# Kernel optimization log

Measured on AMD Instinct MI355X. Metric: run time of the kernel, lower is better.

## Reference

```python
"""One inference step of a hybrid streaming encoder (Hymba-style parallel head groups).

Each layer: x -> RMSNorm(pre) -> ONE combined input projection whose columns are split into
  RG-LRU group  : x-path (D_RG) -> causal depthwise conv (width 4) -> RG-LRU scan;  SiLU gate path (D_RG)
  Conformer group: GLU value+gate (2*D_CV) -> causal depthwise conv (width 31) -> LayerNorm -> swish
                   -> pointwise projection;  SiLU gate path (D_CV)
-> concat of gated branch outputs (D_MIX) -> ONE output projection -> RMSNorm(post) -> residual add.
16 learned meta tokens are prepended to the new (prompt) streams and dropped from y_prompt.

Inputs:
  x_prompt       (BATCH, SEQ, D_MODEL)
  x_sample       (DEC_BATCH, DEC_SEQ, D_MODEL)
  state_rg_h     (DEPTH, DEC_BATCH, D_RG)              RG-LRU hidden state
  state_rg_conv  (DEPTH, DEC_BATCH, RG_CONV-1, D_RG)   last 3 inputs of the RG-LRU short conv
  state_cv_conv  (DEPTH, DEC_BATCH, CV_CONV-1, D_CV)   last 30 inputs of the Conformer depthwise conv
  weights (leading DEPTH axis except meta_tokens (N_META, D_MODEL)).
Outputs (tuple):
  y_prompt (BATCH, SEQ, D_MODEL), y_sample (DEC_BATCH, DEC_SEQ, D_MODEL),
  new_rg_h_prompt (DEPTH, BATCH, D_RG), new_rg_conv_prompt (DEPTH, BATCH, RG_CONV-1, D_RG),
  new_cv_conv_prompt (DEPTH, BATCH, CV_CONV-1, D_CV),
  new_rg_h_sample (DEPTH, DEC_BATCH, D_RG), new_rg_conv_sample (DEPTH, DEC_BATCH, RG_CONV-1, D_RG),
  new_cv_conv_sample (DEPTH, DEC_BATCH, CV_CONV-1, D_CV)
"""
import jax, jax.numpy as jnp
from jax import lax

D_MODEL = 1024
BATCH = 16
SEQ = 2048
DEPTH = 1
DEC_BATCH = 32
DEC_SEQ = 32

N_META = 16
D_RG = 1024
N_RG_HEADS = 16
RG_HEAD_DIM = D_RG // N_RG_HEADS
RG_CONV = 4
RG_C = 8.0
D_CV = 1024
CV_CONV = 31
D_MIX = D_RG + D_CV
D_IN = 2 * D_RG + 3 * D_CV
EPS = 1e-6


def rms_norm(x, g):
    xf = x.astype(jnp.float32)
    y = xf * lax.rsqrt(jnp.mean(xf * xf, axis=-1, keepdims=True) + EPS)
    return (y * g.astype(jnp.float32)).astype(x.dtype)


def layer_norm(x, g, b):
    xf = x.astype(jnp.float32)
    mu = jnp.mean(xf, axis=-1, keepdims=True)
    xc = xf - mu
    var = jnp.mean(xc * xc, axis=-1, keepdims=True)
    y = xc * lax.rsqrt(var + EPS) * g.astype(jnp.float32) + b.astype(jnp.float32)
    return y.astype(x.dtype)


def causal_dwconv(x, buf, w, b):
    width = w.shape[0]
    xp = jnp.concatenate([buf.astype(x.dtype), x], axis=1)
    y = lax.conv_general_dilated(
        xp, w[:, None, :].astype(x.dtype), window_strides=(1,), padding='VALID',
        dimension_numbers=('NWC', 'WIO', 'NWC'), feature_group_count=x.shape[-1])
    return y + b.astype(x.dtype), xp[:, xp.shape[1] - (width - 1):]


def rg_lru(x, h0, w_a, b_a, w_x, b_x, lam):
    bsz, t_len, _ = x.shape
    xf = x.astype(jnp.float32)
    xh = xf.reshape(bsz, t_len, N_RG_HEADS, RG_HEAD_DIM)
    r = jax.nn.sigmoid(jnp.einsum('bthi,hij->bthj', xh, w_a.astype(jnp.float32)).reshape(bsz, t_len, D_RG)
                       + b_a.astype(jnp.float32))
    i = jax.nn.sigmoid(jnp.einsum('bthi,hij->bthj', xh, w_x.astype(jnp.float32)).reshape(bsz, t_len, D_RG)
                       + b_x.astype(jnp.float32))
    log_a = -RG_C * r * jax.nn.softplus(-lam.astype(jnp.float32))
    a = jnp.exp(log_a)
    bx = jnp.sqrt(-jnp.expm1(2.0 * log_a)) * (i * xf)

    def step(h, ab):
        a_t, b_t = ab
        h = a_t * h + b_t
        return h, h

    h_last, hs = lax.scan(step, h0.astype(jnp.float32), (a.swapaxes(0, 1), bx.swapaxes(0, 1)))
    return hs.swapaxes(0, 1).astype(x.dtype), h_last.astype(h0.dtype)


def hybrid_layer(x, rg_buf, rg_h, cv_buf, pre_g, w_in, rg_cw, rg_cb, rg_wa, rg_ba, rg_wx, rg_bx, rg_lam,
                 cv_cw, cv_cb, cv_lg, cv_lb, cv_w2, cv_b2, w_out, post_g):
    xn = rms_norm(x, pre_g)
    u = jnp.einsum('btd,de->bte', xn, w_in.astype(x.dtype))
    xr, gr, cv_v, cv_g, gc = jnp.split(u, [D_RG, 2 * D_RG, 2 * D_RG + D_CV, 2 * D_RG + 2 * D_CV], axis=-1)
    xr, rg_buf_new = causal_dwconv(xr, rg_buf, rg_cw, rg_cb)
    hr, rg_h_new = rg_lru(xr, rg_h, rg_wa, rg_ba, rg_wx, rg_bx, rg_lam)
    y_r = hr * jax.nn.silu(gr)
    v = cv_v * jax.nn.sigmoid(cv_g)
    v, cv_buf_new = causal_dwconv(v, cv_buf, cv_cw, cv_cb)
    v = jax.nn.silu(layer_norm(v, cv_lg, cv_lb))
    y_c = (jnp.einsum('btc,ce->bte', v, cv_w2.astype(x.dtype)) + cv_b2.astype(x.dtype)) * jax.nn.silu(gc)
    y = jnp.einsum('btm,md->btd', jnp.concatenate([y_r, y_c], axis=-1), w_out.astype(x.dtype))
    return x + rms_norm(y, post_g), rg_buf_new, rg_h_new, cv_buf_new


def setup_inputs(seed: int = 0) -> dict:
    key = jax.random.key(seed)
    ks = jax.random.split(key, 24)
    f32 = jnp.float32
    nrm = lambda k, s, sc: jax.random.normal(k, s, f32) * sc
    u = jax.random.uniform(ks[12], (DEPTH, D_RG), f32, 0.9, 0.999)
    a0 = u ** (1.0 / RG_C)
    lam = jnp.log(a0) - jnp.log1p(-a0)
    return {
        'x_prompt': nrm(ks[0], (BATCH, SEQ, D_MODEL), 1.0),
        'x_sample': nrm(ks[1], (DEC_BATCH, DEC_SEQ, D_MODEL), 1.0),
        'state_rg_h': nrm(ks[2], (DEPTH, DEC_BATCH, D_RG), 0.5),
        'state_rg_conv': nrm(ks[3], (DEPTH, DEC_BATCH, RG_CONV - 1, D_RG), 1.0),
        'state_cv_conv': nrm(ks[4], (DEPTH, DEC_BATCH, CV_CONV - 1, D_CV), 0.5),
        'meta_tokens': nrm(ks[5], (N_META, D_MODEL), 1.0),
        'pre_norm_g': 1.0 + nrm(ks[6], (DEPTH, D_MODEL), 0.02),
        'w_in': nrm(ks[7], (DEPTH, D_MODEL, D_IN), D_MODEL ** -0.5),
        'rg_conv_w': nrm(ks[8], (DEPTH, RG_CONV, D_RG), RG_CONV ** -0.5),
        'rg_conv_b': nrm(ks[9], (DEPTH, D_RG), 0.02),
        'rg_wa': nrm(ks[10], (DEPTH, N_RG_HEADS, RG_HEAD_DIM, RG_HEAD_DIM), RG_HEAD_DIM ** -0.5),
        'rg_ba': nrm(ks[11], (DEPTH, D_RG), 0.02),
        'rg_wx': nrm(ks[13], (DEPTH, N_RG_HEADS, RG_HEAD_DIM, RG_HEAD_DIM), RG_HEAD_DIM ** -0.5),
        'rg_bx': nrm(ks[14], (DEPTH, D_RG), 0.02),
        'rg_lambda': lam,
        'cv_conv_w': nrm(ks[15], (DEPTH, CV_CONV, D_CV), CV_CONV ** -0.5),
        'cv_conv_b': nrm(ks[16], (DEPTH, D_CV), 0.02),
        'cv_ln_g': 1.0 + nrm(ks[17], (DEPTH, D_CV), 0.02),
        'cv_ln_b': nrm(ks[18], (DEPTH, D_CV), 0.02),
        'cv_w_pw2': nrm(ks[19], (DEPTH, D_CV, D_CV), D_CV ** -0.5),
        'cv_b_pw2': nrm(ks[20], (DEPTH, D_CV), 0.02),
        'w_out': nrm(ks[21], (DEPTH, D_MIX, D_MODEL), D_MIX ** -0.5),
        'post_norm_g': 1.0 + nrm(ks[22], (DEPTH, D_MODEL), 0.02),
    }


def reference(x_prompt, x_sample, state_rg_h, state_rg_conv, state_cv_conv, meta_tokens, pre_norm_g, w_in,
              rg_conv_w, rg_conv_b, rg_wa, rg_ba, rg_wx, rg_bx, rg_lambda, cv_conv_w, cv_conv_b, cv_ln_g,
              cv_ln_b, cv_w_pw2, cv_b_pw2, w_out, post_norm_g):
    bsz = x_prompt.shape[0]
    dt = x_prompt.dtype
    hp = jnp.concatenate([jnp.broadcast_to(meta_tokens.astype(dt)[None], (bsz, N_META, D_MODEL)), x_prompt], axis=1)
    hs = x_sample
    p_rgh, p_rgc, p_cvc, s_rgh, s_rgc, s_cvc = [], [], [], [], [], []
    for l in range(DEPTH):
        w = (pre_norm_g[l], w_in[l], rg_conv_w[l], rg_conv_b[l], rg_wa[l], rg_ba[l], rg_wx[l], rg_bx[l],
             rg_lambda[l], cv_conv_w[l], cv_conv_b[l], cv_ln_g[l], cv_ln_b[l], cv_w_pw2[l], cv_b_pw2[l],
             w_out[l], post_norm_g[l])
        hp, rgc, rgh, cvc = hybrid_layer(
            hp, jnp.zeros((bsz, RG_CONV - 1, D_RG), dt), jnp.zeros((bsz, D_RG), dt),
            jnp.zeros((bsz, CV_CONV - 1, D_CV), dt), *w)
        p_rgh.append(rgh); p_rgc.append(rgc); p_cvc.append(cvc)
        hs, rgc, rgh, cvc = hybrid_layer(hs, state_rg_conv[l], state_rg_h[l], state_cv_conv[l], *w)
        s_rgh.append(rgh); s_rgc.append(rgc); s_cvc.append(cvc)
    y_prompt = hp[:, N_META:]
    y_sample = hs
    return (y_prompt, y_sample, jnp.stack(p_rgh), jnp.stack(p_rgc), jnp.stack(p_cvc),
            jnp.stack(s_rgh), jnp.stack(s_rgc), jnp.stack(s_cvc))
```

## Files before the change

### kernel.hip

```cpp
#include <hip/hip_runtime.h>
#include <hip/hip_cooperative_groups.h>
#include <cstdio>
#include <cstdint>
namespace cg = cooperative_groups;
namespace pg8 {
#define PG8_LAS __attribute__((address_space(3)))
typedef unsigned short bf16_t;
typedef short bf16x8 __attribute__((ext_vector_type(8)));
typedef float f32x4 __attribute__((ext_vector_type(4)));
typedef unsigned u32x4 __attribute__((ext_vector_type(4)));
constexpr int BM = 256, BK = 64, HALF = 128, HTB = HALF * BK * 2  , STAGE_BYTES = 8 * HTB, NXCD = 8, WGM = 8;

__host__ __device__ __forceinline__ int lds_byte(int r, int c) { const int st = (r >> 4) * 2 + (c >> 5), rr = r & 15, cc = c & 31, ob = rr * 64 + cc * 2; return st * 1024 + (ob ^ (((ob >> 9) & 1) << 5)); }
__host__ __device__ __forceinline__ void stage_rc(int b, int& R, int& C) { const int st = b / 1024, sb = b % 1024, swz = sb ^ (((sb >> 9) & 1) << 5); R = (st >> 1) * 16 + swz / 64; C = (st & 1) * 32 + (swz % 64) / 2; }
__host__ __device__ __forceinline__ int perm32(int rho) { const int n = rho >> 4, i = rho & 15; return 8 * (i >> 2) + 4 * n + (i & 3); }

struct Unit { int pm, pn; };
struct Gemm { const bf16_t* A; const bf16_t* Bt; int M, N, K; };

struct StaticOrder {
    int nM, nN, nwg, G, c;
    __host__ __device__ void init(int M, int N, int G_, int c_) { nM = M / BM; nN = N / BM; nwg = nM * nN; G = G_; c = c_; }
    __host__ __device__ bool next(int i, Unit& u) const {
        const long L = (long)i * G + c; if (L >= nwg) return false;
        int wgid = (int)L; { const int q = nwg / NXCD, r = nwg % NXCD, xcd = wgid % NXCD, off = wgid / NXCD; wgid = (xcd < r ? xcd * (q + 1) : r * (q + 1) + (xcd - r) * q) + off; }
        const int nig = WGM * nN, gid = wgid / nig, fm = gid * WGM, gsz = (nM - fm) < WGM ? (nM - fm) : WGM;
        u.pm = fm + ((wgid % nig) % gsz); u.pn = (wgid % nig) / gsz; return true;
    }
    __device__ __forceinline__ void a_ready(const Unit&) const {}
    __device__ __forceinline__ void done(const Unit&) const {}
};

__device__ __forceinline__ unsigned cvt_pk_bf16(float lo, float hi) { unsigned r; asm volatile("v_cvt_pk_bf16_f32 %0, %1, %2" : "=v"(r) : "v"(lo), "v"(hi)); return r; }
template <class Epi, class Sched, bool ALIGN_EPI = false, bool SP2 = false>
__device__ __forceinline__ void gemm_phase(PG8_LAS unsigned char* lds, const Gemm g, const Sched& S, const Epi& E) {
    const int tid = threadIdx.x, wid = __builtin_amdgcn_readfirstlane(tid >> 6), lane = tid & 63, wr = wid >> 2, wc = wid & 3, fr = lane & 15, fq = lane >> 4;
    const int K = g.K, nt = K / BK;
    unsigned voffA[2], voffB[2];
#pragma unroll
    for (int i = 0; i < 2; ++i) { int R, C; stage_rc(tid * 16 + i * 8192, R, C); const int Rb = Epi::PERM ? ((R & ~31) + perm32(R & 31)) : R;
        voffA[i] = (unsigned)(R * K + C) * 2u; voffB[i] = (unsigned)(Rb * K + C) * 2u; }
    const size_t kstep = (size_t)(BK * 2);
    const size_t hstep = (size_t)HALF * K * 2;
    const size_t tstep = 2 * hstep;
    const unsigned ldsw = (unsigned)wid * 1024u;
    const int aoff = lds_byte(wr * 64 + fr, fq * 8), boff = lds_byte(wc * 32 + fr, fq * 8);
#define PG8_SA(b, h) (((b) * 2 + (h)) * HTB)
#define PG8_SB(b, h) ((4 + (b) * 2 + (h)) * HTB)
#define PG8_STAGE(bufoff, gbase, voff) do { _Pragma("unroll") for (int _i = 0; _i < 2; ++_i) \
        __builtin_amdgcn_global_load_lds((const unsigned*)((const char*)(gbase) + (voff)[_i]), (PG8_LAS unsigned*)(lds + (bufoff) + ldsw + _i * 8192), 16, 0, 0); } while (0)
#define PG8_LDA(dst, b, h) do { _Pragma("unroll") for (int m = 0; m < 4; ++m) _Pragma("unroll") for (int k = 0; k < 2; ++k) dst[m][k] = *(const PG8_LAS bf16x8*)(lds + PG8_SA(b, h) + aoff + m * 2048 + k * 1024); } while (0)
#define PG8_LDB(dst, b, h) do { _Pragma("unroll") for (int n = 0; n < 2; ++n) _Pragma("unroll") for (int k = 0; k < 2; ++k) dst[n][k] = *(const PG8_LAS bf16x8*)(lds + PG8_SB(b, h) + boff + n * 2048 + k * 1024); } while (0)
#define PG8_MMA(ai, bj, At, Bt) do { __builtin_amdgcn_s_setprio(1); _Pragma("unroll") for (int m = 0; m < 4; ++m) _Pragma("unroll") for (int n = 0; n < 2; ++n) _Pragma("unroll") for (int k = 0; k < 2; ++k) \
        acc[ai][bj][m][n] = __builtin_amdgcn_mfma_f32_16x16x32_bf16(Bt[n][k], At[m][k], acc[ai][bj][m][n], 0, 0, 0); __builtin_amdgcn_s_setprio(0); } while (0)
#define PG8_WAIT_V(n) asm volatile("s_waitcnt vmcnt(" #n ")" ::: "memory")
#define PG8_WAIT_L(n) asm volatile("s_waitcnt lgkmcnt(" #n ")" ::: "memory")
#define PG8_BAR __builtin_amdgcn_s_barrier()
#define PG8_SCHED __builtin_amdgcn_sched_barrier(0)
    Unit cur, nxt; int ui = 0;
    if (!S.next(0, cur)) return;
    f32x4 acc[2][2][4][2];
#pragma unroll
    for (int a = 0; a < 2; ++a)
#pragma unroll
        for (int b = 0; b < 2; ++b)
#pragma unroll
            for (int m = 0; m < 4; ++m)
#pragma unroll
                for (int n = 0; n < 2; ++n) acc[a][b][m][n] = (f32x4){0.f, 0.f, 0.f, 0.f};
    bf16x8 At[4][2], B0[2][2], B1[2][2];
    const char* cA = (const char*)g.A + (size_t)cur.pm * tstep; const char* cB = (const char*)g.Bt + (size_t)cur.pn * tstep;
    S.a_ready(cur);
    if constexpr (SP2) {
        PG8_STAGE(PG8_SB(0, 0), cB, voffB); PG8_STAGE(PG8_SB(0, 1), cB + hstep, voffB); PG8_STAGE(PG8_SA(0, 0), cA, voffA); PG8_STAGE(PG8_SA(0, 1), cA + hstep, voffA);
        if (wr == 1) PG8_BAR;
        PG8_WAIT_V(2); PG8_BAR;
        PG8_STAGE(PG8_SB(1, 0), cB + kstep, voffB); PG8_STAGE(PG8_SA(1, 0), cA + kstep, voffA); PG8_STAGE(PG8_SB(1, 1), cB + hstep + kstep, voffB);
        PG8_WAIT_V(6); PG8_BAR;
    } else {
        PG8_STAGE(PG8_SB(0, 0), cB, voffB); PG8_STAGE(PG8_SA(0, 0), cA, voffA); PG8_STAGE(PG8_SB(0, 1), cB + hstep, voffB); PG8_STAGE(PG8_SA(0, 1), cA + hstep, voffA);
        if (wr == 1) PG8_BAR;
        PG8_WAIT_V(4); PG8_BAR;
        PG8_STAGE(PG8_SB(1, 0), cB + kstep, voffB); PG8_STAGE(PG8_SA(1, 0), cA + kstep, voffA); PG8_STAGE(PG8_SB(1, 1), cB + hstep + kstep, voffB);
        PG8_WAIT_V(6); PG8_BAR;
    }
    for (;;) {
        const bool has_next = S.next(ui + 1, nxt);
        const char* nA = has_next ? (const char*)g.A + (size_t)nxt.pm * tstep : cA; const char* nB = has_next ? (const char*)g.Bt + (size_t)nxt.pn * tstep : cB;
        for (int t = 0; t < nt; t += 2) {
            const bool last = (t == nt - 2);
            const char* a1 = cA + (size_t)(t + 1) * kstep;
            const char* a2 = last ? nA : cA + (size_t)(t + 2) * kstep; const char* b2 = last ? nB : cB + (size_t)(t + 2) * kstep;
            const char* a3 = a2 + kstep; const char* b3 = b2 + kstep;
            if (last && has_next) S.a_ready(nxt);
            if constexpr (SP2) {
            PG8_LDB(B0, 0, 0); PG8_LDB(B1, 0, 1); PG8_SCHED; PG8_LDA(At, 0, 0); PG8_STAGE(PG8_SA(1, 1), a1 + hstep, voffA);
            PG8_WAIT_V(8); PG8_WAIT_L(0); PG8_BAR; PG8_MMA(0, 0, At, B0); PG8_MMA(0, 1, At, B1); PG8_BAR; PG8_SCHED;
            PG8_LDA(At, 0, 1); PG8_STAGE(PG8_SB(0, 0), b2, voffB); PG8_STAGE(PG8_SB(0, 1), b2 + hstep, voffB); PG8_STAGE(PG8_SA(0, 0), a2, voffA);
            PG8_WAIT_V(8); PG8_WAIT_L(0); PG8_BAR; PG8_MMA(1, 0, At, B0); PG8_MMA(1, 1, At, B1); PG8_BAR; PG8_SCHED;
            PG8_LDB(B0, 1, 0); PG8_LDB(B1, 1, 1); PG8_SCHED; PG8_LDA(At, 1, 0); PG8_STAGE(PG8_SA(0, 1), a2 + hstep, voffA);
            PG8_WAIT_V(8); PG8_WAIT_L(0); PG8_BAR; PG8_MMA(0, 0, At, B0); PG8_MMA(0, 1, At, B1); PG8_BAR; PG8_SCHED;
            PG8_LDA(At, 1, 1); PG8_STAGE(PG8_SB(1, 0), b3, voffB); PG8_STAGE(PG8_SB(1, 1), b3 + hstep, voffB); PG8_STAGE(PG8_SA(1, 0), a3, voffA);
            PG8_WAIT_V(8); PG8_WAIT_L(0); PG8_BAR; PG8_MMA(1, 0, At, B0); PG8_MMA(1, 1, At, B1); PG8_BAR; PG8_SCHED;
            } else {
            PG8_LDB(B0, 0, 0); PG8_SCHED; PG8_LDA(At, 0, 0); PG8_STAGE(PG8_SA(1, 1), a1 + hstep, voffA);
            PG8_WAIT_L(8); PG8_BAR; PG8_WAIT_L(0); PG8_MMA(0, 0, At, B0); PG8_BAR; PG8_SCHED;
            PG8_LDB(B1, 0, 1); PG8_STAGE(PG8_SB(0, 0), b2, voffB);
            PG8_BAR; PG8_WAIT_L(0); PG8_MMA(0, 1, At, B1); PG8_BAR;
            PG8_LDA(At, 0, 1); PG8_STAGE(PG8_SA(0, 0), a2, voffA);
            PG8_BAR; PG8_WAIT_L(0); PG8_MMA(1, 0, At, B0); PG8_BAR; PG8_SCHED;
            PG8_STAGE(PG8_SB(0, 1), b2 + hstep, voffB);
            PG8_WAIT_V(6); PG8_BAR; PG8_MMA(1, 1, At, B1); PG8_BAR;
            PG8_LDB(B0, 1, 0); PG8_SCHED; PG8_LDA(At, 1, 0); PG8_STAGE(PG8_SA(0, 1), a2 + hstep, voffA);
            PG8_WAIT_L(8); PG8_BAR; PG8_WAIT_L(0); PG8_MMA(0, 0, At, B0); PG8_BAR; PG8_SCHED;
            PG8_LDB(B1, 1, 1); PG8_STAGE(PG8_SB(1, 0), b3, voffB);
            PG8_BAR; PG8_WAIT_L(0); PG8_MMA(0, 1, At, B1); PG8_BAR;
            PG8_LDA(At, 1, 1); PG8_STAGE(PG8_SA(1, 0), a3, voffA);
            PG8_BAR; PG8_WAIT_L(0); PG8_MMA(1, 0, At, B0); PG8_BAR; PG8_SCHED;
            PG8_STAGE(PG8_SB(1, 1), b3 + hstep, voffB);
            PG8_WAIT_V(6); PG8_BAR; PG8_MMA(1, 1, At, B1); PG8_BAR;
            }
        }
        if constexpr (ALIGN_EPI) { if (wr == 0) PG8_BAR; }
        if constexpr (!Epi::AFTER_DRAIN) { E(acc, cur, wr, wc, fr, fq); S.done(cur); }
        if (!has_next) break;
#pragma unroll
        for (int a = 0; a < 2; ++a)
#pragma unroll
            for (int b = 0; b < 2; ++b)
#pragma unroll
                for (int m = 0; m < 4; ++m)
#pragma unroll
                    for (int n = 0; n < 2; ++n) acc[a][b][m][n] = (f32x4){0.f, 0.f, 0.f, 0.f};
        cur = nxt; cA = nA; cB = nB; ++ui;
        if constexpr (ALIGN_EPI) { if (wr == 1) PG8_BAR; }
    }
    PG8_WAIT_V(0);
    if constexpr (!ALIGN_EPI) { if (wr == 0) PG8_BAR; }
    PG8_BAR;
    if constexpr (Epi::AFTER_DRAIN) { E.fused(acc, cur, wr, wc, fr, fq, lds, wid, lane); S.done(cur); }
#undef PG8_SA
#undef PG8_SB
#undef PG8_STAGE
#undef PG8_LDA
#undef PG8_LDB
#undef PG8_MMA
#undef PG8_WAIT_V
#undef PG8_WAIT_L
#undef PG8_BAR
#undef PG8_SCHED
}
}

#ifndef PG8_SP2
#define PG8_SP2 true
#endif
#ifndef PG8_ALIGN
#define PG8_ALIGN true
#endif

constexpr int DM = 1024, NB = 16, SEQ = 2048, NMETA = 16, TP = SEQ + NMETA;
constexpr int DB = 32, DS = 32;
constexpr int MP = NB * TP, MS = DB * DS, M = MP + MS;
constexpr int DIN = 5120, DMIX = 2048;
constexpr int NSEQ = NB + DB;
constexpr float EPS = 1e-6f;
static_assert(M % 256 == 0, "M tiles");

constexpr size_t MiB = 1u << 20;
constexpr size_t ACT = (size_t)M * 1024 * 2;
constexpr size_t WS_WIN = 1 * MiB, WS_W2 = 11 * MiB, WS_WOUT = 13 * MiB;
constexpr size_t WS_XN = 20 * MiB;
constexpr size_t WS_XR = WS_XN + ACT, WS_GR = WS_XR + ACT, WS_V = WS_GR + ACT, WS_GC = WS_V + ACT, WS_YCAT = WS_GC + ACT;
constexpr size_t WS_END = WS_YCAT + 2 * ACT;
constexpr size_t WS_Y = WS_XR;

constexpr size_t O_YP = 0, O_YS = (size_t)NB * SEQ * DM, O_RGH_P = O_YS + (size_t)MS * DM, O_RGC_P = O_RGH_P + NB * 1024,
                 O_CVC_P = O_RGC_P + NB * 3 * 1024, O_RGH_S = O_CVC_P + NB * 30 * 1024, O_RGC_S = O_RGH_S + DB * 1024,
                 O_CVC_S = O_RGC_S + DB * 3 * 1024, O_END = O_CVC_S + DB * 30 * 1024;

constexpr int LDS_BYTES = 147456;

#define GAS __attribute__((address_space(1)))
#define LAS __attribute__((address_space(3)))
typedef unsigned short bf16;
typedef unsigned v4u __attribute__((ext_vector_type(4)));
typedef unsigned v2u __attribute__((ext_vector_type(2)));
typedef float f32x4 __attribute__((ext_vector_type(4)));
typedef float f32x2 __attribute__((ext_vector_type(2)));
typedef short bf16x8 __attribute__((ext_vector_type(8)));
#define LDS_WAIT() asm volatile("s_waitcnt lgkmcnt(0)" ::: "memory")

__device__ __forceinline__ unsigned pk2(float lo, float hi) { return pg8::cvt_pk_bf16(lo, hi); }
__device__ __forceinline__ float bflo(unsigned u) { return __builtin_bit_cast(float, u << 16); }
__device__ __forceinline__ float bfhi(unsigned u) { return __builtin_bit_cast(float, u & 0xffff0000u); }
__device__ __forceinline__ float fsigmoid(float x) { return __builtin_amdgcn_rcpf(1.0f + __builtin_amdgcn_exp2f(-1.4426950408889634f * x)); }
__device__ __forceinline__ float fsilu(float x) { return x * fsigmoid(x); }
__device__ __forceinline__ float wave_sum(float v) {
#pragma unroll
    for (int o = 1; o < 64; o <<= 1) v += __shfl_xor(v, o);
    return v;
}

struct Args { const float* in[23]; float* out; unsigned char* ws; int ph_lo, ph_hi; };

struct Epi1 {
    static constexpr bool PERM = true, AFTER_DRAIN = false;
    bf16 *XR, *GR, *V, *GC;
    __device__ __forceinline__ void operator()(const pg8::f32x4 (&acc)[2][2][4][2], const pg8::Unit& u, int wr, int wc, int fr, int fq) const {
        const int row0 = u.pm * 256 + wr * 64 + fr; const int pn = u.pn;
        if (pn >= 8 && pn < 16) {
            const int col0 = 128 * (pn - 8) + wc * 32 + 8 * fq;
#pragma unroll
            for (int ai = 0; ai < 2; ++ai)
#pragma unroll
                for (int m = 0; m < 4; ++m) {
                    float o[8];
#pragma unroll
                    for (int n = 0; n < 2; ++n)
#pragma unroll
                        for (int e = 0; e < 4; ++e) o[4 * n + e] = acc[ai][0][m][n][e] * fsigmoid(acc[ai][1][m][n][e]);
                    v4u w; w.x = pk2(o[0], o[1]); w.y = pk2(o[2], o[3]); w.z = pk2(o[4], o[5]); w.w = pk2(o[6], o[7]);
                    *(v4u*)(V + (size_t)(row0 + ai * 128 + m * 16) * 1024 + col0) = w;
                }
        } else {
            bf16* base; int colt; bool act;
            if (pn < 4) { base = XR; colt = pn * 256; act = false; }
            else if (pn < 8) { base = GR; colt = (pn - 4) * 256; act = true; }
            else { base = GC; colt = (pn - 16) * 256; act = true; }
            const int col0 = colt + wc * 32 + 8 * fq;
#pragma unroll
            for (int ai = 0; ai < 2; ++ai)
#pragma unroll
                for (int m = 0; m < 4; ++m) {
                    bf16* rowp = base + (size_t)(row0 + ai * 128 + m * 16) * 1024 + col0;
#pragma unroll
                    for (int bj = 0; bj < 2; ++bj) {
                        float o[8];
#pragma unroll
                        for (int n = 0; n < 2; ++n)
#pragma unroll
                            for (int e = 0; e < 4; ++e) { const float x = acc[ai][bj][m][n][e]; o[4 * n + e] = act ? fsilu(x) : x; }
                        v4u w; w.x = pk2(o[0], o[1]); w.y = pk2(o[2], o[3]); w.z = pk2(o[4], o[5]); w.w = pk2(o[6], o[7]);
                        *(v4u*)(rowp + bj * 128) = w;
                    }
                }
        }
    }
};
struct Epi2 {
    static constexpr bool PERM = true, AFTER_DRAIN = false;
    bf16* YCAT; const bf16* GC; const float* bias;
    __device__ __forceinline__ void operator()(const pg8::f32x4 (&acc)[2][2][4][2], const pg8::Unit& u, int wr, int wc, int fr, int fq) const {
        const int row0 = u.pm * 256 + wr * 64 + fr, col0 = u.pn * 256 + wc * 32 + 8 * fq;
        f32x4 bv[2][2];
#pragma unroll
        for (int bj = 0; bj < 2; ++bj)
#pragma unroll
            for (int n = 0; n < 2; ++n) bv[bj][n] = *(const f32x4*)(bias + col0 + bj * 128 + 4 * n);
#pragma unroll
        for (int ai = 0; ai < 2; ++ai)
#pragma unroll
            for (int m = 0; m < 4; ++m) {
                const size_t r = (size_t)(row0 + ai * 128 + m * 16);
#pragma unroll
                for (int bj = 0; bj < 2; ++bj) {
                    const v4u g = *(const v4u*)(GC + r * 1024 + col0 + bj * 128);
                    const f32x4 v0 = acc[ai][bj][m][0] + bv[bj][0], v1 = acc[ai][bj][m][1] + bv[bj][1];
                    v4u w; w.x = pk2(v0[0] * bflo(g.x), v0[1] * bfhi(g.x)); w.y = pk2(v0[2] * bflo(g.y), v0[3] * bfhi(g.y));
                    w.z = pk2(v1[0] * bflo(g.z), v1[1] * bfhi(g.z)); w.w = pk2(v1[2] * bflo(g.w), v1[3] * bfhi(g.w));
                    *(v4u*)(YCAT + r * 2048 + 1024 + col0 + bj * 128) = w;
                }
            }
    }
};
struct Epi3 {
    static constexpr bool PERM = false, AFTER_DRAIN = false;
    float* C;
    __device__ __forceinline__ void operator()(const pg8::f32x4 (&acc)[2][2][4][2], const pg8::Unit& u, int wr, int wc, int fr, int fq) const {
        const int row0 = u.pm * 256 + wr * 64 + fr, col0 = u.pn * 256 + wc * 32 + 4 * fq;
#pragma unroll
        for (int ai = 0; ai < 2; ++ai)
#pragma unroll
            for (int m = 0; m < 4; ++m) { float* rowp = C + (size_t)(row0 + ai * 128 + m * 16) * 1024 + col0;
#pragma unroll
                for (int bj = 0; bj < 2; ++bj)
#pragma unroll
                    for (int n = 0; n < 2; ++n) *(f32x4*)(rowp + bj * 128 + n * 16) = acc[ai][bj][m][n]; }
    }
};

__device__ __forceinline__ void p0_transpose_item(const float* W, int K, int N, bf16* WT, int k0, int n0, int dst_row0, LAS float* scr, int lane) {
#pragma unroll 8
    for (int i = 0; i < 32; ++i) { const int kk = 2 * i + (lane >> 5); scr[kk * 33 + (lane & 31)] = W[(size_t)(k0 + kk) * N + n0 + (lane & 31)]; }
    LDS_WAIT();
    const int c = lane & 7;
#pragma unroll
    for (int j = 0; j < 4; ++j) { const int n = (lane >> 3) + 8 * j; const LAS float* s = scr + (8 * c) * 33 + n;
        v4u o; o.x = pk2(s[0 * 33], s[1 * 33]); o.y = pk2(s[2 * 33], s[3 * 33]); o.z = pk2(s[4 * 33], s[5 * 33]); o.w = pk2(s[6 * 33], s[7 * 33]);
        *(v4u*)(WT + (size_t)(dst_row0 + n) * K + k0 + 8 * c) = o; }
    LDS_WAIT();
}
__device__ __forceinline__ int win_dst_row(int n) {
    if (n < 2048 || n >= 4096) return n;
    if (n < 3072) { const int c = n - 2048; return 2048 + 256 * (c >> 7) + (c & 127); }
    const int c = n - 3072; return 2048 + 256 * (c >> 7) + 128 + (c & 127);
}
__device__ __forceinline__ const float* x_row_ptr(const float* xp, const float* xs, const float* meta, int r) {
    if (r < MP) { const int b = r / TP, t = r - b * TP; return t < NMETA ? meta + (size_t)t * DM : xp + ((size_t)b * SEQ + (t - NMETA)) * DM; }
    return xs + (size_t)(r - MP) * DM;
}
__device__ __forceinline__ void p0_prologue(const Args& a, LAS unsigned char* lds, int gw, int NGW, int wave, int lane) {
    LAS float* scr = (LAS float*)(lds + wave * 16384);
    constexpr int I_IN = 16 * 160, I_W2 = 16 * 32, I_WO = 32 * 32;
    bf16* WinT = (bf16*)(a.ws + WS_WIN); bf16* W2T = (bf16*)(a.ws + WS_W2); bf16* WoT = (bf16*)(a.ws + WS_WOUT);
    for (int it = gw; it < I_IN + I_W2 + I_WO; it += NGW) {
        int r = it;
        if (r < I_IN) { const int kb = r / 160, nb = r % 160; p0_transpose_item(a.in[7], 1024, DIN, WinT, 64 * kb, 32 * nb, win_dst_row(32 * nb), scr, lane); continue; } r -= I_IN;
        if (r < I_W2) { const int kb = r / 32, nb = r % 32; p0_transpose_item(a.in[19], 1024, 1024, W2T, 64 * kb, 32 * nb, 32 * nb, scr, lane); continue; } r -= I_W2;
        { const int kb = r / 32, nb = r % 32; p0_transpose_item(a.in[21], 2048, 1024, WoT, 64 * kb, 32 * nb, 32 * nb, scr, lane); }
    }
    bf16* XN = (bf16*)(a.ws + WS_XN);
    const f32x4* gp = (const f32x4*)a.in[6] + lane;
    f32x4 g[4];
#pragma unroll
    for (int j = 0; j < 4; ++j) g[j] = gp[64 * j];
    for (int r = gw; r < M; r += NGW) {
        const f32x4* xr = (const f32x4*)x_row_ptr(a.in[0], a.in[1], a.in[5], r) + lane;
        f32x4 v[4]; float s = 0.f;
#pragma unroll
        for (int j = 0; j < 4; ++j) { v[j] = xr[64 * j]; s += (v[j].x * v[j].x + v[j].y * v[j].y) + (v[j].z * v[j].z + v[j].w * v[j].w); }
        const float rstd = 1.0f / sqrtf(wave_sum(s) * (1.f / DM) + EPS);
        v2u* o8 = (v2u*)(XN + (size_t)r * DM) + lane;
#pragma unroll
        for (int j = 0; j < 4; ++j) { v2u o; o.x = pk2(v[j].x * rstd * g[j].x, v[j].y * rstd * g[j].y); o.y = pk2(v[j].z * rstd * g[j].z, v[j].w * rstd * g[j].w); o8[64 * j] = o; }
    }
}

constexpr int RG_XS = 0, RG_GS = 18944, RG_XC = 37376, RG_YS = 72192, RG_TOT = 90624, RG_CW = 98816, RG_BF = 100096;
constexpr int XS_STRIDE = 144, XC_STRIDE = 68;

__device__ __forceinline__ void rg_prefetch(v4u (&px)[3], v4u (&pg)[2], const bf16* XR, const bf16* GR, const float* rgbuf, int row0, int T, int h, int c0, int tid) {
#pragma unroll
    for (int j = 0; j < 3; ++j) {
        const int idx = tid + 512 * j, row = idx >> 3, seg = idx & 7, t = c0 - 3 + row;
        v4u v = (v4u){0u, 0u, 0u, 0u};
        if (row < 131) {
            if (t >= 0 && t < T) v = *(const v4u*)(XR + (size_t)(row0 + t) * 1024 + h * 64 + seg * 8);
            else if (t < 0 && rgbuf) { const f32x4* p = (const f32x4*)(rgbuf + (3 + t) * 1024 + h * 64 + seg * 8); const f32x4 a = p[0], b = p[1];
                v.x = pk2(a.x, a.y); v.y = pk2(a.z, a.w); v.z = pk2(b.x, b.y); v.w = pk2(b.z, b.w); }
        }
        px[j] = v;
    }
#pragma unroll
    for (int j = 0; j < 2; ++j) {
        const int idx = tid + 512 * j, row = idx >> 3, seg = idx & 7, t = c0 + row;
        v4u v = (v4u){0u, 0u, 0u, 0u};
        if (t < T) v = *(const v4u*)(GR + (size_t)(row0 + t) * 1024 + h * 64 + seg * 8);
        pg[j] = v;
    }
}

__device__ __forceinline__ void rg_item(const Args& a, LAS unsigned char* lds, int s, int h) {
    const int tid = threadIdx.x, lane = tid & 63, w = __builtin_amdgcn_readfirstlane(tid >> 6), fr = lane & 15, fq = lane >> 4;
    const bf16* XR = (const bf16*)(a.ws + WS_XR); const bf16* GR = (const bf16*)(a.ws + WS_GR); bf16* YCAT = (bf16*)(a.ws + WS_YCAT);
    int row0, T; const float* h0 = nullptr; const float* rgbuf = nullptr; float* hout;
    if (s < NB) { row0 = s * TP; T = TP; hout = a.out + O_RGH_P + (size_t)s * 1024; }
    else { const int q = s - NB; row0 = MP + q * DS; T = DS; h0 = a.in[2] + (size_t)q * 1024; rgbuf = a.in[3] + (size_t)q * 3 * 1024; hout = a.out + O_RGH_S + (size_t)q * 1024; }
    const int nch = (T + 127) >> 7;
    LAS float* cwl = (LAS float*)(lds + RG_CW);
    if (tid < 320) { const int k = tid >> 6, c = tid & 63; cwl[tid] = (k < 4) ? a.in[8][k * 1024 + h * 64 + c] : a.in[9][h * 64 + c]; }
    {
        const int mat = tid >> 8, i4 = tid & 255, k = i4 >> 2, nt = i4 & 3, ks = k >> 5, fqk = (k & 31) >> 3, e = k & 7;
        const float* wsrc = (mat ? a.in[12] : a.in[10]) + (size_t)h * 4096 + k * 64 + nt * 16;
        LAS unsigned short* dst = (LAS unsigned short*)(lds + RG_BF + ((mat * 8 + nt * 2 + ks) * 64 + fqk * 16) * 16 + e * 2);
#pragma unroll
        for (int q = 0; q < 4; ++q) { const f32x4 v = ((const f32x4*)wsrc)[q];
            dst[(4 * q + 0) * 8] = (unsigned short)(pk2(v.x, 0.f) & 0xffffu); dst[(4 * q + 1) * 8] = (unsigned short)(pk2(v.y, 0.f) & 0xffffu);
            dst[(4 * q + 2) * 8] = (unsigned short)(pk2(v.z, 0.f) & 0xffffu); dst[(4 * q + 3) * 8] = (unsigned short)(pk2(v.w, 0.f) & 0xffffu); }
    }
    float ba_[4], bx_[4], nsp[4], hc[4];
#pragma unroll
    for (int nt = 0; nt < 4; ++nt) { const int c = h * 64 + 16 * nt + fr; ba_[nt] = a.in[11][c]; bx_[nt] = a.in[13][c];
        const float x = -a.in[14][c]; const float sp = fmaxf(x, 0.f) + log1pf(expf(-fabsf(x)));
        nsp[nt] = -8.0f * sp * 1.4426950408889634f; hc[nt] = h0 ? h0[c] : 0.f; }

    v4u px[3], pg[2];
    rg_prefetch(px, pg, XR, GR, rgbuf, row0, T, h, 0, tid);
    LAS float* xcw = (LAS float*)(lds + RG_XC + w * (16 * XC_STRIDE * 4));
    LAS unsigned char* ysw = lds + RG_YS + w * (16 * XS_STRIDE);
    for (int ch = 0; ch < nch; ++ch) {
        const int c0 = ch * 128, par = ch & 1;
#pragma unroll
        for (int j = 0; j < 3; ++j) { const int idx = tid + 512 * j, row = idx >> 3, seg = idx & 7; if (row < 131) *(LAS v4u*)(lds + RG_XS + row * XS_STRIDE + seg * 16) = px[j]; }
#pragma unroll
        for (int j = 0; j < 2; ++j) { const int idx = tid + 512 * j, row = idx >> 3, seg = idx & 7; *(LAS v4u*)(lds + RG_GS + row * XS_STRIDE + seg * 16) = pg[j]; }
        __syncthreads();
        if (ch + 1 < nch) rg_prefetch(px, pg, XR, GR, rgbuf, row0, T, h, c0 + 128, tid);
        bf16x8 Af[2];
#pragma unroll
        for (int ks = 0; ks < 2; ++ks) {
            const int cb = 32 * ks + 8 * fq;
            f32x4 lo = *(const LAS f32x4*)(cwl + 256 + cb), hi = *(const LAS f32x4*)(cwl + 256 + cb + 4);
#pragma unroll
            for (int k = 0; k < 4; ++k) {
                const v4u xv = *(const LAS v4u*)(lds + RG_XS + (16 * w + fr + k) * XS_STRIDE + cb * 2);
                const f32x4 wl = *(const LAS f32x4*)(cwl + 64 * k + cb), wh = *(const LAS f32x4*)(cwl + 64 * k + cb + 4);
                lo.x += wl.x * bflo(xv.x); lo.y += wl.y * bfhi(xv.x); lo.z += wl.z * bflo(xv.y); lo.w += wl.w * bfhi(xv.y);
                hi.x += wh.x * bflo(xv.z); hi.y += wh.y * bfhi(xv.z); hi.z += wh.z * bflo(xv.w); hi.w += wh.w * bfhi(xv.w);
            }
            v4u u; u.x = pk2(lo.x, lo.y); u.y = pk2(lo.z, lo.w); u.z = pk2(hi.x, hi.y); u.w = pk2(hi.z, hi.w);
            Af[ks] = __builtin_bit_cast(bf16x8, u);
            *(LAS f32x4*)(xcw + fr * XC_STRIDE + cb) = lo; *(LAS f32x4*)(xcw + fr * XC_STRIDE + cb + 4) = hi;
        }
        f32x4 accA[4], accX[4];
#pragma unroll
        for (int nt = 0; nt < 4; ++nt) { accA[nt] = (f32x4){0.f, 0.f, 0.f, 0.f}; accX[nt] = (f32x4){0.f, 0.f, 0.f, 0.f};
#pragma unroll
            for (int ks = 0; ks < 2; ++ks) { const bf16x8 Ba = *(const LAS bf16x8*)(lds + RG_BF + ((nt * 2 + ks) * 64 + lane) * 16), Bx = *(const LAS bf16x8*)(lds + RG_BF + ((8 + nt * 2 + ks) * 64 + lane) * 16);
                                             accA[nt] = __builtin_amdgcn_mfma_f32_16x16x32_bf16(Af[ks], Ba, accA[nt], 0, 0, 0);
                                             accX[nt] = __builtin_amdgcn_mfma_f32_16x16x32_bf16(Af[ks], Bx, accX[nt], 0, 0, 0); } }
        LDS_WAIT();
        float hl[4][4], pl[4][4], sg[4][4], PE[4], HE[4];
#pragma unroll
        for (int nt = 0; nt < 4; ++nt) {
            float P = 1.f, H = 0.f;
#pragma unroll
            for (int j = 0; j < 4; ++j) {
                const int row = 4 * fq + j, cc = 16 * nt + fr;
                const float xc = xcw[row * XC_STRIDE + cc];
                const unsigned short gsv = *(const LAS unsigned short*)(lds + RG_GS + (16 * w + row) * XS_STRIDE + cc * 2);
                sg[nt][j] = __builtin_bit_cast(float, (unsigned)gsv << 16);
                const float r = fsigmoid(accA[nt][j] + ba_[nt]), ig = fsigmoid(accX[nt][j] + bx_[nt]);
                float av = __builtin_amdgcn_exp2f(r * nsp[nt]);
                float bv = __builtin_amdgcn_sqrtf(fmaxf(fmaf(-av, av, 1.0f), 0.f)) * (ig * xc);
                if (c0 + 16 * w + row >= T) { av = 1.f; bv = 0.f; }
                H = fmaf(av, H, bv); P *= av; hl[nt][j] = H; pl[nt][j] = P;
            }
            float Pi = P, Hi = H;
            { const float tp = __shfl_up(Pi, 16), th = __shfl_up(Hi, 16); if (fq >= 1) { Hi = fmaf(Pi, th, Hi); Pi *= tp; } }
            { const float tp = __shfl_up(Pi, 32), th = __shfl_up(Hi, 32); if (fq >= 2) { Hi = fmaf(Pi, th, Hi); Pi *= tp; } }
            { const float tp = __shfl_up(Pi, 16), th = __shfl_up(Hi, 16); PE[nt] = fq >= 1 ? tp : 1.f; HE[nt] = fq >= 1 ? th : 0.f; }
            if (fq == 3) *(LAS f32x2*)(lds + RG_TOT + ((par * 8 + w) * 64 + 16 * nt + fr) * 8) = (f32x2){Pi, Hi};
        }
        __syncthreads();
#pragma unroll
        for (int nt = 0; nt < 4; ++nt) {
            float run = hc[nt], cin = 0.f;
#pragma unroll
            for (int ww = 0; ww < 8; ++ww) { const f32x2 t = *(const LAS f32x2*)(lds + RG_TOT + ((par * 8 + ww) * 64 + 16 * nt + fr) * 8);
                if (ww == w) cin = run; run = fmaf(t.x, run, t.y); }
            hc[nt] = run;
            const float G = fmaf(PE[nt], cin, HE[nt]);
#pragma unroll
            for (int j = 0; j < 4; ++j) { const float hv = fmaf(pl[nt][j], G, hl[nt][j]); const float y = hv * sg[nt][j];
                *(LAS unsigned short*)(ysw + (4 * fq + j) * XS_STRIDE + (16 * nt + fr) * 2) = (unsigned short)(pk2(y, 0.f) & 0xffffu); }
        }
        LDS_WAIT();
        { const int row = lane >> 2, q = lane & 3, t = c0 + 16 * w + row;
          const v4u y0 = *(const LAS v4u*)(ysw + row * XS_STRIDE + q * 32), y1 = *(const LAS v4u*)(ysw + row * XS_STRIDE + q * 32 + 16);
          if (t < T) { bf16* dst = YCAT + (size_t)(row0 + t) * 2048 + h * 64 + q * 16; *(v4u*)dst = y0; *(v4u*)(dst + 8) = y1; } }
    }
    if (w == 0 && fq == 0) {
#pragma unroll
        for (int nt = 0; nt < 4; ++nt) hout[h * 64 + 16 * nt + fr] = hc[nt];
    }
    __syncthreads();
}

__device__ __forceinline__ void cv_item(const Args& a, LAS unsigned char* lds, int s, int t0, const f32x2 (&cw)[31], f32x2 cb) {
    const int tid = threadIdx.x, lane = tid & 63, w = __builtin_amdgcn_readfirstlane(tid >> 6);
    const bf16* V = (const bf16*)(a.ws + WS_V); bf16* VN = (bf16*)(a.ws + WS_XN);
    int row0; const float* cvbuf = nullptr;
    if (s < NB) row0 = s * TP; else { const int q = s - NB; row0 = MP + q * DS; cvbuf = a.in[4] + (size_t)q * 30 * 1024; }
    unsigned vin[46];
#pragma unroll
    for (int i = 0; i < 46; ++i) {
        const int j = t0 + i;
        if (j < 30) { if (cvbuf) { const f32x2 f = *(const f32x2*)(cvbuf + j * 1024 + 2 * tid); vin[i] = pk2(f.x, f.y); } else vin[i] = 0u; }
        else vin[i] = *(const unsigned*)(V + (size_t)(row0 + j - 30) * 1024 + 2 * tid);
    }
    f32x2 o[16];
#pragma unroll
    for (int k = 0; k < 16; ++k) o[k] = cb;
#pragma unroll
    for (int i = 0; i < 46; ++i) {
        const f32x2 x = (f32x2){bflo(vin[i]), bfhi(vin[i])};
#pragma unroll
        for (int k = 0; k < 16; ++k) { const int tap = i - k; if (tap >= 0 && tap <= 30) o[k] = cw[tap] * x + o[k]; }
    }
    LAS float* cbuf = (LAS float*)lds;
#pragma unroll
    for (int k = 0; k < 16; ++k) *(LAS f32x2*)(cbuf + k * 1024 + 2 * tid) = o[k];
    __syncthreads();
#pragma unroll
    for (int rr = 0; rr < 2; ++rr) {
        const int row = 2 * w + rr;
        f32x4 v[4]; float sum = 0.f;
#pragma unroll
        for (int j = 0; j < 4; ++j) { v[j] = *(const LAS f32x4*)(cbuf + row * 1024 + 4 * lane + 256 * j); sum += (v[j].x + v[j].y) + (v[j].z + v[j].w); }
        const float mean = wave_sum(sum) * (1.f / 1024.f); float q = 0.f;
#pragma unroll
        for (int j = 0; j < 4; ++j) { v[j] = v[j] - mean; q += (v[j].x * v[j].x + v[j].y * v[j].y) + (v[j].z * v[j].z + v[j].w * v[j].w); }
        const float rstd = 1.0f / sqrtf(wave_sum(q) * (1.f / 1024.f) + EPS);
        v2u* dst = (v2u*)(VN + (size_t)(row0 + t0 + row) * 1024) + lane;
#pragma unroll
        for (int j = 0; j < 4; ++j) {
            const f32x4 g = *((const f32x4*)a.in[17] + lane + 64 * j), b = *((const f32x4*)a.in[18] + lane + 64 * j);
            const f32x4 y = v[j] * rstd * g + b;
            v2u ov; ov.x = pk2(fsilu(y.x), fsilu(y.y)); ov.y = pk2(fsilu(y.z), fsilu(y.w)); dst[64 * j] = ov;
        }
    }
    __syncthreads();
}

__global__ void __launch_bounds__(512, 2) hymba_fwd(Args args) {
    extern __shared__ __attribute__((aligned(16))) unsigned char lds_raw[];
    cg::grid_group grid = cg::this_grid();
    LAS unsigned char* lds = (LAS unsigned char*)lds_raw;
    const int tid = threadIdx.x, lane = tid & 63, wave = __builtin_amdgcn_readfirstlane(tid >> 6);
    const int G = gridDim.x, bx = blockIdx.x;
    const int vcu = (G % 8 == 0) ? (bx % 8) * (G / 8) + bx / 8 : bx;
    const int gw = vcu * 8 + wave, NGW = G * 8;
    const int lo = args.ph_lo, hi = args.ph_hi;
#define IN(k) (lo <= (k) && (k) < hi)
#define BOTH(k) (IN(k) && IN((k) + 1))
    unsigned char* ws = args.ws;

    if (IN(0)) { p0_prologue(args, lds, gw, NGW, wave, lane); if (BOTH(0)) grid.sync(); }

    if (IN(1)) {
        pg8::Gemm g{(const bf16*)(ws + WS_XN), (const bf16*)(ws + WS_WIN), M, DIN, 1024}; pg8::StaticOrder S; S.init(M, DIN, G, bx);
        Epi1 E{(bf16*)(ws + WS_XR), (bf16*)(ws + WS_GR), (bf16*)(ws + WS_V), (bf16*)(ws + WS_GC)};
        pg8::gemm_phase<Epi1, pg8::StaticOrder, PG8_ALIGN, PG8_SP2>(lds, g, S, E);
        if (BOTH(1)) grid.sync();
    }

    if (IN(2)) {
        __syncthreads();
        for (int it = bx; it < NB * 16; it += G) rg_item(args, lds, it >> 4, it & 15);
        {
            f32x2 cw[31];
#pragma unroll
            for (int k = 0; k < 31; ++k) cw[k] = *(const f32x2*)(args.in[15] + k * 1024 + 2 * tid);
            const f32x2 cb = *(const f32x2*)(args.in[16] + 2 * tid);
            constexpr int NCV_P = NB * (TP / 16), NCV = NCV_P + DB * (DS / 16);
            for (int it = bx; it < NCV; it += G) {
                int s, t0;
                if (it < NCV_P) { s = it / (TP / 16); t0 = (it - s * (TP / 16)) * 16; } else { const int r = it - NCV_P; s = NB + (r >> 1); t0 = (r & 1) * 16; }
                cv_item(args, lds, s, t0, cw, cb);
            }
        }
        for (int it = bx; it < DB * 16; it += G) rg_item(args, lds, NB + (it >> 4), it & 15);
        {
            const bf16* XR = (const bf16*)(ws + WS_XR); const bf16* V = (const bf16*)(ws + WS_V);
            const int gt = vcu * 512 + tid, NGT = G * 512;
            for (int i = gt; i < NSEQ * 33 * 512; i += NGT) {
                const int c2 = i & 511, rr = (i >> 9) % 33, s = (i >> 9) / 33;
                int row0, T; float* o3; float* o30;
                if (s < NB) { row0 = s * TP; T = TP; o3 = args.out + O_RGC_P + (size_t)s * 3 * 1024; o30 = args.out + O_CVC_P + (size_t)s * 30 * 1024; }
                else { const int q = s - NB; row0 = MP + q * DS; T = DS; o3 = args.out + O_RGC_S + (size_t)q * 3 * 1024; o30 = args.out + O_CVC_S + (size_t)q * 30 * 1024; }
                if (rr < 3) { const unsigned u = *(const unsigned*)(XR + (size_t)(row0 + T - 3 + rr) * 1024 + 2 * c2); *(f32x2*)(o3 + rr * 1024 + 2 * c2) = (f32x2){bflo(u), bfhi(u)}; }
                else { const int r2 = rr - 3; const unsigned u = *(const unsigned*)(V + (size_t)(row0 + T - 30 + r2) * 1024 + 2 * c2); *(f32x2*)(o30 + r2 * 1024 + 2 * c2) = (f32x2){bflo(u), bfhi(u)}; }
            }
        }
        if (BOTH(2)) grid.sync();
    }

    if (IN(3)) {
        pg8::Gemm g{(const bf16*)(ws + WS_XN), (const bf16*)(ws + WS_W2), M, 1024, 1024}; pg8::StaticOrder S; S.init(M, 1024, G, bx);
        Epi2 E{(bf16*)(ws + WS_YCAT), (const bf16*)(ws + WS_GC), args.in[20]};
        pg8::gemm_phase<Epi2, pg8::StaticOrder, PG8_ALIGN, PG8_SP2>(lds, g, S, E);
        if (BOTH(3)) grid.sync();
    }

    if (IN(4)) {
        pg8::Gemm g{(const bf16*)(ws + WS_YCAT), (const bf16*)(ws + WS_WOUT), M, 1024, 2048}; pg8::StaticOrder S; S.init(M, 1024, G, bx);
        Epi3 E{(float*)(ws + WS_Y)};
        pg8::gemm_phase<Epi3, pg8::StaticOrder, PG8_ALIGN, PG8_SP2>(lds, g, S, E);
        if (BOTH(4)) grid.sync();
    }

    if (IN(5)) {
        const float* Y = (const float*)(ws + WS_Y);
        const f32x4* gp = (const f32x4*)args.in[22] + lane;
        f32x4 g[4];
#pragma unroll
        for (int j = 0; j < 4; ++j) g[j] = gp[64 * j];
        for (int r = gw; r < M; r += NGW) {
            const float* xrow; float* orow;
            if (r < MP) { const int b = r / TP, t = r - b * TP; if (t < NMETA) continue; const size_t o = ((size_t)b * SEQ + (t - NMETA)) * DM; xrow = args.in[0] + o; orow = args.out + O_YP + o; }
            else { const size_t o = (size_t)(r - MP) * DM; xrow = args.in[1] + o; orow = args.out + O_YS + o; }
            const f32x4* yr = (const f32x4*)(Y + (size_t)r * DM) + lane;
            f32x4 v[4]; float s = 0.f;
#pragma unroll
            for (int j = 0; j < 4; ++j) { v[j] = yr[64 * j]; s += (v[j].x * v[j].x + v[j].y * v[j].y) + (v[j].z * v[j].z + v[j].w * v[j].w); }
            const float rstd = 1.0f / sqrtf(wave_sum(s) * (1.f / DM) + EPS);
#pragma unroll
            for (int j = 0; j < 4; ++j) { const f32x4 xv = ((const f32x4*)xrow)[lane + 64 * j]; ((f32x4*)orow)[lane + 64 * j] = xv + v[j] * rstd * g[j]; }
        }
    }
#undef IN
#undef BOTH
}

extern "C" void kernel_launch(void* const* d_in, const int* in_sizes, int n_in, void* d_out, int out_size, void* d_ws, size_t ws_size, hipStream_t stream) {
    static int grid = 0;
    if (grid == 0) {
        if (n_in != 23 || out_size != (int)O_END || ws_size < WS_END) { fprintf(stderr, "kernel_launch: unexpected problem (n_in %d, out %d, ws %zu; need ws >= %zu)\n", n_in, out_size, ws_size, (size_t)WS_END); grid = -1; return; }
        int dev = 0, cus = 0, per_cu = 0;
        if (hipGetDevice(&dev) != hipSuccess || hipDeviceGetAttribute(&cus, hipDeviceAttributeMultiprocessorCount, dev) != hipSuccess) { grid = -1; return; }
        if (hipFuncSetAttribute((const void*)hymba_fwd, hipFuncAttributeMaxDynamicSharedMemorySize, LDS_BYTES) != hipSuccess) { fprintf(stderr, "kernel_launch: hipFuncSetAttribute failed\n"); grid = -1; return; }
        if (hipOccupancyMaxActiveBlocksPerMultiprocessor(&per_cu, (const void*)hymba_fwd, 512, LDS_BYTES) != hipSuccess || per_cu < 1) { fprintf(stderr, "kernel_launch: occupancy query says %d\n", per_cu); per_cu = 1; }
        (void)hipGetLastError();
        grid = cus;
    }
    if (grid < 0) return;
    Args a{};
    for (int i = 0; i < 23; ++i) a.in[i] = (const float*)d_in[i];
    a.out = (float*)d_out; a.ws = (unsigned char*)d_ws; a.ph_lo = 0; a.ph_hi = 6;
    void* kargs[] = {&a};
    hipError_t e = hipLaunchCooperativeKernel((const void*)hymba_fwd, dim3(grid), dim3(512), kargs, LDS_BYTES, stream);
    if (e != hipSuccess) fprintf(stderr, "kernel_launch: cooperative launch failed: %s (grid %d)\n", hipGetErrorString(e), grid);
}
```

Measured before the change: 1.036 ms.

## Fuse post-RMSNorm and residual into output GEMM epilogue via cross-tile row-sum exchange

The output projection GEMM epilogue now computes per-row partial sums of squares, publishes them to global slots, and waits on a per-row-block atomic counter until all four column tiles have arrived. It then applies the post RMSNorm, gain and residual add and writes the final outputs directly. This removes the fp32 Y round trip through workspace, the grid sync and the separate norm phase. It relies on all four column tiles of a row block being resident at the same time (a spin wait with a timeout), uses a new tile ordering, and rounds the grid down to a multiple of 8 CUs.

```diff
diff --git a/kernel.hip b/kernel.hip
--- a/kernel.hip
+++ b/kernel.hip
@@ -290,6 +290,74 @@
     }
 };
 
+constexpr size_t CTL_CNT = 0, CTL_SLOTS = 65536;
+struct OrderP4 {
+    int nwg, G, c;
+    __device__ void init(int M_, int G_, int c_) { nwg = (M_ / 256) * 4; G = G_; c = c_; }
+    __device__ bool next(int i, pg8::Unit& u) const { const int L = i * G + c; if (L >= nwg) return false; u.pm = L >> 2; u.pn = L & 3; return true; }
+    __device__ __forceinline__ void a_ready(const pg8::Unit&) const {}
+    __device__ __forceinline__ void done(const pg8::Unit&) const {}
+};
+struct EpiFinal {
+    static constexpr bool PERM = false, AFTER_DRAIN = false;
+    const float* xp; const float* xs; float* out; const float* g; float* slots; unsigned* cnt; LAS float* scr;
+    __device__ __forceinline__ void operator()(const pg8::f32x4 (&acc)[2][2][4][2], const pg8::Unit& u, int wr, int wc, int fr, int fq) const {
+        const int tid = threadIdx.x, lane = tid & 63, wid = __builtin_amdgcn_readfirstlane(tid >> 6);
+        LAS float* P = scr; LAS float* S = scr + 1024;
+#pragma unroll
+        for (int ai = 0; ai < 2; ++ai)
+#pragma unroll
+            for (int m = 0; m < 4; ++m) {
+                float s = 0.f;
+#pragma unroll
+                for (int bj = 0; bj < 2; ++bj)
+#pragma unroll
+                    for (int n = 0; n < 2; ++n) { const pg8::f32x4 x = acc[ai][bj][m][n]; s += (x[0] * x[0] + x[1] * x[1]) + (x[2] * x[2] + x[3] * x[3]); }
+                s += __shfl_xor(s, 16); s += __shfl_xor(s, 32);
+                if (fq == 0) P[(ai * 128 + wr * 64 + m * 16 + fr) * 4 + wc] = s;
+            }
+        asm volatile("s_waitcnt lgkmcnt(0)" ::: "memory"); __builtin_amdgcn_s_barrier(); asm volatile("" ::: "memory");
+        if (tid < 256) { const f32x4 p = *(const LAS f32x4*)(P + tid * 4);
+            __hip_atomic_store(slots + ((size_t)(u.pm * 256 + tid) * 4 + u.pn), (p.x + p.y) + (p.z + p.w), __ATOMIC_RELAXED, __HIP_MEMORY_SCOPE_AGENT); }
+        asm volatile("s_waitcnt vmcnt(0)" ::: "memory");
+        if (wid < 4 && lane == 0) __hip_atomic_fetch_add(cnt + 64 * u.pm, 1u, __ATOMIC_RELAXED, __HIP_MEMORY_SCOPE_AGENT);
+        if (wid == 0) {
+            unsigned spins = 0;
+            while ((unsigned)__builtin_amdgcn_readfirstlane(__hip_atomic_load(cnt + 64 * u.pm, __ATOMIC_RELAXED, __HIP_MEMORY_SCOPE_AGENT)) < 16u) { __builtin_amdgcn_s_sleep(2); if (++spins > (1u << 22)) break; }
+            __builtin_amdgcn_fence(__ATOMIC_ACQUIRE, "agent");
+        }
+        asm volatile("s_waitcnt vmcnt(0) lgkmcnt(0)" ::: "memory"); __builtin_amdgcn_s_barrier(); asm volatile("" ::: "memory");
+        if (tid < 256) { const float* sl = slots + (size_t)(u.pm * 256 + tid) * 4; float t = 0.f;
+#pragma unroll
+            for (int q = 0; q < 4; ++q) t += __hip_atomic_load(sl + q, __ATOMIC_RELAXED, __HIP_MEMORY_SCOPE_AGENT);
+            S[tid] = 1.0f / sqrtf(t * (1.f / 1024.f) + EPS); }
+        asm volatile("s_waitcnt lgkmcnt(0)" ::: "memory"); __builtin_amdgcn_s_barrier(); asm volatile("" ::: "memory");
+        const int col0 = u.pn * 256 + wc * 32 + 4 * fq;
+        f32x4 gv[2][2];
+#pragma unroll
+        for (int bj = 0; bj < 2; ++bj)
+#pragma unroll
+            for (int n = 0; n < 2; ++n) gv[bj][n] = *(const f32x4*)(g + col0 + bj * 128 + n * 16);
+#pragma unroll
+        for (int ai = 0; ai < 2; ++ai)
+#pragma unroll
+            for (int m = 0; m < 4; ++m) {
+                const int rl = ai * 128 + wr * 64 + m * 16 + fr, r = u.pm * 256 + rl; const float rs = S[rl];
+                const float* xrow; float* orow; bool ok = true;
+                if (r < MP) { const int b = r / TP, t = r - b * TP; ok = t >= NMETA; const size_t o = ((size_t)b * SEQ + (ok ? t - NMETA : 0)) * DM; xrow = xp + o; orow = out + O_YP + o; }
+                else { const size_t o = (size_t)(r - MP) * DM; xrow = xs + o; orow = out + O_YS + o; }
+                if (ok) {
+#pragma unroll
+                    for (int bj = 0; bj < 2; ++bj)
+#pragma unroll
+                        for (int n = 0; n < 2; ++n) { const f32x4 xv = *(const f32x4*)(xrow + col0 + bj * 128 + n * 16);
+                            *(f32x4*)(orow + col0 + bj * 128 + n * 16) = xv + acc[ai][bj][m][n] * rs * gv[bj][n]; }
+                }
+                asm volatile("" ::: "memory");
+            }
+    }
+};
+
 __device__ __forceinline__ void p0_transpose_item(const float* W, int K, int N, bf16* WT, int k0, int n0, int dst_row0, LAS float* scr, int lane) {
 #pragma unroll 8
     for (int i = 0; i < 32; ++i) { const int kk = 2 * i + (lane >> 5); scr[kk * 33 + (lane & 31)] = W[(size_t)(k0 + kk) * N + n0 + (lane & 31)]; }
@@ -320,6 +388,7 @@
         if (r < I_W2) { const int kb = r / 32, nb = r % 32; p0_transpose_item(a.in[19], 1024, 1024, W2T, 64 * kb, 32 * nb, 32 * nb, scr, lane); continue; } r -= I_W2;
         { const int kb = r / 32, nb = r % 32; p0_transpose_item(a.in[21], 2048, 1024, WoT, 64 * kb, 32 * nb, 32 * nb, scr, lane); }
     }
+    if (gw < 133) { if (lane == 0) *((unsigned*)(a.ws + CTL_CNT) + 64 * gw) = 0u; }
     bf16* XN = (bf16*)(a.ws + WS_XN);
     const f32x4* gp = (const f32x4*)a.in[6] + lane;
     f32x4 g[4];
@@ -575,30 +644,9 @@
     }
 
     if (IN(4)) {
-        pg8::Gemm g{(const bf16*)(ws + WS_YCAT), (const bf16*)(ws + WS_WOUT), M, 1024, 2048}; pg8::StaticOrder S; S.init(M, 1024, G, bx);
-        Epi3 E{(float*)(ws + WS_Y)};
-        pg8::gemm_phase<Epi3, pg8::StaticOrder, PG8_ALIGN, PG8_SP2>(lds, g, S, E);
-        if (BOTH(4)) grid.sync();
-    }
-
-    if (IN(5)) {
-        const float* Y = (const float*)(ws + WS_Y);
-        const f32x4* gp = (const f32x4*)args.in[22] + lane;
-        f32x4 g[4];
-#pragma unroll
-        for (int j = 0; j < 4; ++j) g[j] = gp[64 * j];
-        for (int r = gw; r < M; r += NGW) {
-            const float* xrow; float* orow;
-            if (r < MP) { const int b = r / TP, t = r - b * TP; if (t < NMETA) continue; const size_t o = ((size_t)b * SEQ + (t - NMETA)) * DM; xrow = args.in[0] + o; orow = args.out + O_YP + o; }
-            else { const size_t o = (size_t)(r - MP) * DM; xrow = args.in[1] + o; orow = args.out + O_YS + o; }
-            const f32x4* yr = (const f32x4*)(Y + (size_t)r * DM) + lane;
-            f32x4 v[4]; float s = 0.f;
-#pragma unroll
-            for (int j = 0; j < 4; ++j) { v[j] = yr[64 * j]; s += (v[j].x * v[j].x + v[j].y * v[j].y) + (v[j].z * v[j].z + v[j].w * v[j].w); }
-            const float rstd = 1.0f / sqrtf(wave_sum(s) * (1.f / DM) + EPS);
-#pragma unroll
-            for (int j = 0; j < 4; ++j) { const f32x4 xv = ((const f32x4*)xrow)[lane + 64 * j]; ((f32x4*)orow)[lane + 64 * j] = xv + v[j] * rstd * g[j]; }
-        }
+        pg8::Gemm g{(const bf16*)(ws + WS_YCAT), (const bf16*)(ws + WS_WOUT), M, 1024, 2048}; OrderP4 S; S.init(M, G, vcu);
+        EpiFinal E{args.in[0], args.in[1], args.out, args.in[22], (float*)(ws + CTL_SLOTS), (unsigned*)(ws + CTL_CNT), (LAS float*)(lds + 131072)};
+        pg8::gemm_phase<EpiFinal, OrderP4, true, PG8_SP2>(lds, g, S, E);
     }
 #undef IN
 #undef BOTH
@@ -613,13 +661,21 @@
         if (hipFuncSetAttribute((const void*)hymba_fwd, hipFuncAttributeMaxDynamicSharedMemorySize, LDS_BYTES) != hipSuccess) { fprintf(stderr, "kernel_launch: hipFuncSetAttribute failed\n"); grid = -1; return; }
         if (hipOccupancyMaxActiveBlocksPerMultiprocessor(&per_cu, (const void*)hymba_fwd, 512, LDS_BYTES) != hipSuccess || per_cu < 1) { fprintf(stderr, "kernel_launch: occupancy query says %d\n", per_cu); per_cu = 1; }
         (void)hipGetLastError();
-        grid = cus;
+        grid = cus - (cus % 8);
     }
     if (grid < 0) return;
     Args a{};
     for (int i = 0; i < 23; ++i) a.in[i] = (const float*)d_in[i];
-    a.out = (float*)d_out; a.ws = (unsigned char*)d_ws; a.ph_lo = 0; a.ph_hi = 6;
+    a.out = (float*)d_out; a.ws = (unsigned char*)d_ws;
     void* kargs[] = {&a};
+#ifdef PROBE_DBL
+    const int cuts[4] = {0, PROBE_DBL + 1, PROBE_DBL + 1, 5}; const int los[3] = {0, PROBE_DBL, PROBE_DBL + 1};
+    for (int li = 0; li < 3; ++li) { a.ph_lo = los[li]; a.ph_hi = cuts[li + 1]; if (a.ph_lo >= a.ph_hi) continue;
+        hipError_t e = hipLaunchCooperativeKernel((const void*)hymba_fwd, dim3(grid), dim3(512), kargs, LDS_BYTES, stream);
+        if (e != hipSuccess) fprintf(stderr, "kernel_launch: cooperative launch failed: %s (grid %d)\n", hipGetErrorString(e), grid); }
+#else
+    a.ph_lo = 0; a.ph_hi = 5;
     hipError_t e = hipLaunchCooperativeKernel((const void*)hymba_fwd, dim3(grid), dim3(512), kargs, LDS_BYTES, stream);
     if (e != hipSuccess) fprintf(stderr, "kernel_launch: cooperative launch failed: %s (grid %d)\n", hipGetErrorString(e), grid);
-}
+#endif
+}
```

New measurement: 989.8 us. 4.5% less time.
